# Kernel tuning notes

Measured on AMD Instinct MI355X. Metric: run time of the kernel, lower is better.

The kernel has to match this reference:

```python
import jax, jax.numpy as jnp
from jax import lax
import numpy as np

D_MODEL = 1024
BATCH = 4
SEQ = 4096
DEPTH = 4
DEC_BATCH = 8
DEC_SEQ = 8192

N_EVEN = (DEPTH + 1) // 2
N_ODD = DEPTH // 2
NORM_EPS = 1e-6
CHUNK = 64
Q_BLOCK = 128

GLA_HEADS = 4
GLA_DK = D_MODEL // 8
GLA_DV = D_MODEL // 4
GLA_LR = 16
GLA_GATE_NORM = 16.0
GLA_K_TOT = GLA_HEADS * GLA_DK
GLA_V_TOT = GLA_HEADS * GLA_DV

POOL_GROUPS = 4
POOL_WINDOWS = (2, 4, 8, 16)
POOL_DG = D_MODEL // 8
POOL_W = POOL_GROUPS * POOL_DG

MLA_HEADS = 8
MLA_NOPE = D_MODEL // 16
MLA_ROPE = D_MODEL // 32
MLA_DV = D_MODEL // 16
MLA_Q_LORA = 3 * D_MODEL // 8
MLA_KV_LORA = D_MODEL // 4
MLA_W = MLA_HEADS * MLA_DV
ROPE_THETA = 10000.0

ML_HEADS = 4
ML_DH = D_MODEL // 8
ML_W = ML_HEADS * ML_DH

E_SPLITS = (GLA_K_TOT, GLA_K_TOT, GLA_V_TOT, GLA_V_TOT, 2 * GLA_LR, POOL_W, POOL_W)
E_COLS = sum(E_SPLITS)
E_OUT = GLA_V_TOT + POOL_W
O_SPLITS = (MLA_Q_LORA, MLA_KV_LORA, MLA_ROPE, MLA_W, ML_W, ML_W, ML_W, ML_W, 4 * ML_HEADS, ML_W)
O_COLS = sum(O_SPLITS)
O_OUT = MLA_W + ML_W


F32 = jnp.float32


def rmsnorm(x, g):
    xf = x.astype(F32)
    y = xf * lax.rsqrt(jnp.mean(xf * xf, axis=-1, keepdims=True) + NORM_EPS) * g.astype(F32)
    return y.astype(x.dtype)


def head_rmsnorm(o, g):
    y = o * lax.rsqrt(jnp.mean(o * o, axis=-1, keepdims=True) + NORM_EPS) * g.astype(F32)
    B, H, S, d = y.shape
    return y.transpose(0, 2, 1, 3).reshape(B, S, H * d)


def split_cols(z, sizes):
    idx = [int(i) for i in np.cumsum(sizes)[:-1]]
    return jnp.split(z, idx, axis=-1)


def to_heads(t, n_heads):
    B, S, _ = t.shape
    return t.reshape(B, S, n_heads, -1).transpose(0, 2, 1, 3)


def flip_seq(t):
    return jnp.flip(t, axis=2)


def chunk_first(t):
    B, H, S = t.shape[:3]
    t = t.reshape(B, H, S // CHUNK, CHUNK, *t.shape[3:])
    return jnp.moveaxis(t, 2, 0)


def chunk_last(t):
    t = jnp.moveaxis(t, 0, 2)
    B, H, N, L = t.shape[:4]
    return t.reshape(B, H, N * L, *t.shape[4:])


def gla_scan(q, k, v, log_a, inclusive):
    B, H, S, dk = q.shape
    dv = v.shape[-1]
    mask = jnp.tril(jnp.ones((CHUNK, CHUNK), bool), 0 if inclusive else -1)

    def step(state, inp):
        qc, kc, vc, ac = inp
        b = jnp.cumsum(ac, axis=-2)
        b_last = b[..., -1:, :]
        qe = qc * jnp.exp(b)
        a = jnp.einsum('bhid,bhjd->bhij', qe, kc * jnp.exp(-b))
        a = jnp.where(mask, a, 0.0)
        o = jnp.einsum('bhij,bhjv->bhiv', a, vc) + jnp.einsum('bhid,bhdv->bhiv', qe, state)
        state = (jnp.exp(b_last)[..., 0, :, None] * state
                 + jnp.einsum('bhjd,bhjv->bhdv', kc * jnp.exp(b_last - b), vc))
        return state, o

    init = jnp.zeros((B, H, dk, dv), F32)
    _, o = lax.scan(step, init, (chunk_first(q), chunk_first(k), chunk_first(v), chunk_first(log_a)))
    return chunk_last(o)


def mlstm_scan(q, k, v, log_i, log_f, inclusive):
    B, H, S, dk = q.shape
    dv = v.shape[-1]
    mask = jnp.tril(jnp.ones((CHUNK, CHUNK), bool), 0 if inclusive else -1)

    def step(carry, inp):
        C, n, m = carry
        qc, kc, vc, li, lf = inp
        b = jnp.cumsum(lf, axis=-1)
        g = b[..., -1]
        d = jnp.where(mask, b[..., :, None] - b[..., None, :] + li[..., None, :], -jnp.inf)
        inter = b + m[..., None]
        m_t = jnp.maximum(inter, jnp.max(d, axis=-1))
        s = jnp.einsum('bhid,bhjd->bhij', qc, kc) * jnp.exp(d - m_t[..., None])
        e = jnp.exp(inter - m_t)
        num = jnp.einsum('bhij,bhjv->bhiv', s, vc) + e[..., None] * jnp.einsum('bhid,bhdv->bhiv', qc, C)
        den = jnp.sum(s, axis=-1) + e * jnp.einsum('bhid,bhd->bhi', qc, n)
        h = num / jnp.maximum(jnp.abs(den), jnp.exp(-m_t))[..., None]
        lw = g[..., None] - b + li
        m_new = jnp.maximum(g + m, jnp.max(lw, axis=-1))
        wk = jnp.exp(lw - m_new[..., None])
        decay = jnp.exp(g + m - m_new)
        C = decay[..., None, None] * C + jnp.einsum('bhj,bhjd,bhjv->bhdv', wk, kc, vc)
        n = decay[..., None] * n + jnp.einsum('bhj,bhjd->bhd', wk, kc)
        return (C, n, m_new), h

    init = (jnp.zeros((B, H, dk, dv), F32), jnp.zeros((B, H, dk), F32), jnp.zeros((B, H), F32))
    _, h = lax.scan(step, init, (chunk_first(q), chunk_first(k), chunk_first(v),
                                 chunk_first(log_i), chunk_first(log_f)))
    return chunk_last(h)


def multiscale_pool(u, pool_w, pool_scale):
    B, S, _ = u.shape
    ug = u.astype(F32).reshape(B, S, POOL_GROUPS, POOL_DG)
    cs = jnp.concatenate([jnp.zeros_like(ug[:, :1]), jnp.cumsum(ug, axis=1)], axis=1)
    pos = jnp.arange(S)
    outs = []
    for gi, w in enumerate(POOL_WINDOWS):
        lo = jnp.clip(pos - w // 2, 0, S)
        hi = jnp.clip(pos + w // 2, 0, S)
        csg = cs[:, :, gi]
        win_sum = jnp.take(csg, hi, axis=1) - jnp.take(csg, lo, axis=1)
        cnt = (hi - lo).astype(F32)[None, :, None]
        outs.append(win_sum / cnt - ug[:, :, gi])
    pooled = jnp.stack(outs, axis=2)
    mixed = jnp.einsum('bsgc,gcd->bsgd', pooled, pool_w.astype(F32)).reshape(B, S, POOL_W)
    return mixed * pool_scale.astype(F32)


def rope_tables(S):
    inv = ROPE_THETA ** (-jnp.arange(0, MLA_ROPE, 2, dtype=F32) / MLA_ROPE)
    ang = jnp.arange(S, dtype=F32)[:, None] * inv[None, :]
    return jnp.cos(ang), jnp.sin(ang)


def apply_rope(x, cos, sin):
    xf = x.astype(F32)
    x1, x2 = jnp.split(xf, 2, axis=-1)
    return jnp.concatenate([x1 * cos - x2 * sin, x2 * cos + x1 * sin], axis=-1).astype(x.dtype)


def mla_attention(q_nope, q_rope, k_nope, k_rope, v):
    B, S, H, _ = q_nope.shape
    scale = (MLA_NOPE + MLA_ROPE) ** -0.5
    nb = S // Q_BLOCK

    def blocks(t):
        return jnp.moveaxis(t.reshape(B, nb, Q_BLOCK, *t.shape[2:]), 1, 0)

    def attend(qs):
        qn, qr = qs
        s = (jnp.einsum('bqhd,bkhd->bhqk', qn, k_nope, preferred_element_type=F32)
             + jnp.einsum('bqhr,bkr->bhqk', qr, k_rope, preferred_element_type=F32)) * scale
        p = jax.nn.softmax(s, axis=-1)
        return jnp.einsum('bhqk,bkhd->bqhd', p.astype(v.dtype), v)

    o = lax.map(attend, (blocks(q_nope), blocks(q_rope)))
    return jnp.moveaxis(o, 0, 1).reshape(B, S, H * MLA_DV)


def even_layer(h, w_in, a_up, a_bias, gla_norm_g, pool_w, pool_scale, w_out):
    B, S, _ = h.shape
    z = h @ w_in
    q, k, v, gla_gate, a_lr, pool_u, pool_gate = split_cols(z, E_SPLITS)
    q = to_heads(q, GLA_HEADS).astype(F32) * GLA_DK ** -0.5
    k = to_heads(k, GLA_HEADS).astype(F32)
    v = to_heads(v, GLA_HEADS).astype(F32)
    lr_f, lr_b = jnp.split(a_lr, 2, axis=-1)
    log_a_f = jax.nn.log_sigmoid((lr_f @ a_up[0] + a_bias[0]).astype(F32)) / GLA_GATE_NORM
    log_a_b = jax.nn.log_sigmoid((lr_b @ a_up[1] + a_bias[1]).astype(F32)) / GLA_GATE_NORM
    log_a_f = to_heads(log_a_f, GLA_HEADS)
    log_a_b = to_heads(log_a_b, GLA_HEADS)
    o = (gla_scan(q, k, v, log_a_f, True)
         + flip_seq(gla_scan(flip_seq(q), flip_seq(k), flip_seq(v), flip_seq(log_a_b), False)))
    gla_out = head_rmsnorm(o, gla_norm_g).astype(h.dtype) * jax.nn.silu(gla_gate)
    pool_out = multiscale_pool(pool_u, pool_w, pool_scale).astype(h.dtype) * jax.nn.silu(pool_gate)
    return jnp.concatenate([gla_out, pool_out], axis=-1) @ w_out


def odd_layer(h, cos, sin, w_in, q_norm_g, q_up, kv_norm_g, kv_up, if_bias, ml_norm_g, w_out):
    B, S, _ = h.shape
    z = h @ w_in
    cq, ckv, k_rope, mla_gate, mq, mk, mv, mo, mif, ml_gate = split_cols(z, O_SPLITS)
    qh = (rmsnorm(cq, q_norm_g) @ q_up).reshape(B, S, MLA_HEADS, MLA_NOPE + MLA_ROPE)
    q_nope, q_rope = qh[..., :MLA_NOPE], qh[..., MLA_NOPE:]
    kvh = (rmsnorm(ckv, kv_norm_g) @ kv_up).reshape(B, S, MLA_HEADS, MLA_NOPE + MLA_DV)
    k_nope, v_mla = kvh[..., :MLA_NOPE], kvh[..., MLA_NOPE:]
    q_rope = apply_rope(q_rope, cos[:, None, :], sin[:, None, :])
    k_rope = apply_rope(k_rope, cos, sin)
    mla_out = mla_attention(q_nope, q_rope, k_nope, k_rope, v_mla) * jax.nn.silu(mla_gate)
    q = to_heads(mq, ML_HEADS).astype(F32)
    k = to_heads(mk, ML_HEADS).astype(F32) * ML_DH ** -0.5
    v = to_heads(mv, ML_HEADS).astype(F32)
    gates = (mif.astype(F32) + if_bias.astype(F32)).reshape(B, S, 4, ML_HEADS).transpose(2, 0, 3, 1)
    li_f, li_b = gates[0], gates[1]
    lf_f, lf_b = jax.nn.log_sigmoid(gates[2]), jax.nn.log_sigmoid(gates[3])
    hm = (mlstm_scan(q, k, v, li_f, lf_f, True)
          + flip_seq(mlstm_scan(flip_seq(q), flip_seq(k), flip_seq(v), flip_seq(li_b), flip_seq(lf_b), False)))
    ml_out = head_rmsnorm(hm, ml_norm_g) * jax.nn.sigmoid(mo.astype(F32))
    ml_out = ml_out.astype(h.dtype) * jax.nn.silu(ml_gate)
    return jnp.concatenate([mla_out.astype(h.dtype), ml_out], axis=-1) @ w_out


def trunk(x, norm_g, final_norm_g, e_w_in, e_gla_a_up, e_gla_a_bias, e_gla_norm_g, e_pool_w,
          e_pool_scale, e_w_out, o_w_in, o_q_norm_g, o_q_up, o_kv_norm_g, o_kv_up, o_if_bias,
          o_mlstm_norm_g, o_w_out):
    S = x.shape[1]
    cos, sin = rope_tables(S)
    for layer in range(DEPTH):
        h = rmsnorm(x, norm_g[layer])
        i = layer // 2
        if layer % 2 == 0:
            y = even_layer(h, e_w_in[i], e_gla_a_up[i], e_gla_a_bias[i], e_gla_norm_g[i],
                           e_pool_w[i], e_pool_scale[i], e_w_out[i])
        else:
            y = odd_layer(h, cos, sin, o_w_in[i], o_q_norm_g[i], o_q_up[i], o_kv_norm_g[i], o_kv_up[i],
                          o_if_bias[i], o_mlstm_norm_g[i], o_w_out[i])
        x = x + y.astype(x.dtype)
    return rmsnorm(x, final_norm_g)


def setup_inputs(seed: int = 0) -> dict:
    key = jax.random.key(seed)
    ks = jax.random.split(key, 24)
# ... rest of the reference not shown
```

## Files before the change

kernel.hip:

```cpp
#include <hip/hip_runtime.h>
#include <hip/hip_cooperative_groups.h>
#include <cstdio>
namespace cg = cooperative_groups;

#ifndef SINGLE_LAUNCH
#define SINGLE_LAUNCH 1
#endif
#ifndef PHMASK
#define PHMASK 0xFFFF
#endif
#define PH_ON(b) ((PHMASK >> (b)) & 1)
#ifndef PROBE_GEMM
#define PROBE_GEMM 0
#endif
#ifndef PROBE_ATTN
#define PROBE_ATTN 0
#endif
#ifndef PROBE_CHAIN
#define PROBE_CHAIN 0
#endif
#ifndef PROBE_A
#define PROBE_A 0
#endif
#ifndef PROBE_B
// ... 10 lines not shown

constexpr int T_TOK = 81920;
constexpr int T_P = 16384;
constexpr int DM = 1024;
constexpr int NE = 4128, NE_PAD = 4352;
constexpr int NO = 4272, NO_PAD = 4352;
constexpr float EPS = 1e-6f;
constexpr int NPHASE = 26;
constexpr int LDS_BYTES = 72 * 1024;

struct Params {
  const float *x_prompt, *x_sample, *norm_g, *final_norm_g, *e_w_in, *e_a_up, *e_a_bias, *e_gla_norm_g,
      *e_pool_w, *e_pool_scale, *e_w_out, *o_w_in, *o_q_norm_g, *o_q_up, *o_kv_norm_g, *o_kv_up, *o_if_bias,
      *o_ml_norm_g, *o_w_out;
  float* out;
  bf16_t *WinE, *WinO, *WoutE, *WoutO, *QupT, *KVupT, *PoolWT, *AupT;
  int* counters;
  unsigned* bar;
  float* SSQ;
  bf16_t *Qb, *Kt, *VtE, *Gb, *LRb, *PUb, *PGb, *TMP, *QEb, *KdTb;
  float* EB;
  bf16_t *CQb, *CKVb, *KRb, *MGb, *MQb, *MKb, *MKt, *MVt, *MOb, *MLGb, *NUMIf, *NUMIb, *Qa, *KNb, *VtA;
  float *MIF, *EBI, *WKg, *DENI, *DEC;
  int ph_lo, ph_hi;
};

typedef __bf16 hbf2 __attribute__((ext_vector_type(2)));
typedef float hf2 __attribute__((ext_vector_type(2)));
__device__ __forceinline__ bf16_t f2bf(float f) {
  __bf16 b = (__bf16)f;
  return __builtin_bit_cast(bf16_t, b);
}
__device__ __forceinline__ unsigned pk2bf(float a, float b) {
  hf2 v = {a, b};
  hbf2 r = __builtin_convertvector(v, hbf2);
  return __builtin_bit_cast(unsigned, r);
}
__device__ __forceinline__ float bf2f(bf16_t b) { return __uint_as_float(((unsigned)b) << 16); }
__device__ __forceinline__ f32x4 mfma16(bf16x8 a, bf16x8 b, f32x4 c) {
  return __builtin_amdgcn_mfma_f32_16x16x32_bf16(a, b, c, 0, 0, 0);
}
__device__ __forceinline__ float logsigmoidf_(float x) { return fminf(x, 0.f) - log1pf(__expf(-fabsf(x))); }
__device__ __forceinline__ float siluf_(float x) { return x / (1.f + __expf(-x)); }
__device__ __forceinline__ float sigmoidf_(float x) { return 1.f / (1.f + __expf(-x)); }
__device__ __forceinline__ int otid() { int t = threadIdx.x; asm volatile("" : "+v"(t)); return t; }
__device__ __forceinline__ float bperm(int srclane, float v) { return __int_as_float(__builtin_amdgcn_ds_bpermute(srclane << 2, __float_as_int(v))); }
__device__ __forceinline__ float sxor(float v, int m, int lane) { return bperm(lane ^ m, v); }
typedef unsigned u32x2_t __attribute__((ext_vector_type(2)));
__device__ __forceinline__ float rowmax4(float v) {
  u32x2_t r = __builtin_amdgcn_permlane16_swap(__float_as_uint(v), __float_as_uint(v), false, false);
  v = fmaxf(__uint_as_float(r[0]), __uint_as_float(r[1]));
  r = __builtin_amdgcn_permlane32_swap(__float_as_uint(v), __float_as_uint(v), false, false);
  return fmaxf(__uint_as_float(r[0]), __uint_as_float(r[1]));
}
__device__ __forceinline__ bf16x8 zero8() { bf16x8 z = {0, 0, 0, 0, 0, 0, 0, 0}; return z; }
__device__ __forceinline__ f32x4 zero4() { f32x4 z = {0.f, 0.f, 0.f, 0.f}; return z; }

__device__ __forceinline__ int seq_pos(int tok) { return tok < T_P ? (tok & 4095) : ((tok - T_P) & 8191); }
__device__ __forceinline__ const float* xrow(const float* xa, const float* xb, int tok) {
  return tok < T_P ? xa + (long)tok * DM : xb + (long)(tok - T_P) * DM;
}


#define XB_TMO      128
#define XB_XCNT(j)  (256  + 64 * (j))
#define XB_XSUB(j)  (1280 + 64 * (j))
#define XB_XGEN(j)  (2304 + 64 * (j))
#define XB_TOP      3328
#define XB_TOPGEN   3392
#define XCD_BAR_WORDS 3456
#define XB_SPIN_CAP (1u << 22)
#define LAS __attribute__((address_space(3)))
__device__ __forceinline__ unsigned xb_ld(unsigned* p) { return __hip_atomic_load(p, __ATOMIC_RELAXED, __HIP_MEMORY_SCOPE_AGENT); }
__device__ __forceinline__ unsigned xb_add(unsigned* p, unsigned v) { return __hip_atomic_fetch_add(p, v, __ATOMIC_RELAXED, __HIP_MEMORY_SCOPE_AGENT); }
__device__ __forceinline__ unsigned xb_xcc_id() { return (unsigned)__builtin_amdgcn_s_getreg((3 << 11) | 20) & 0xFu; }
#define XB_SPIN(cond, bar) do { unsigned _sp = 0; while (cond) { __builtin_amdgcn_s_sleep(1); \
    if ((++_sp & 255u) == 0u) { if (xb_ld(&(bar)[XB_TMO])) break; if (_sp > XB_SPIN_CAP) { atomicAdd(&(bar)[XB_TMO], 1u); break; } } } } while (0)
struct XcdBarrier { unsigned* bar; unsigned x; volatile LAS unsigned* st; };
__device__ __forceinline__ XcdBarrier xcd_barrier_post(unsigned* bar, volatile LAS unsigned* st) {
  XcdBarrier b; b.bar = bar; b.x = xb_xcc_id(); b.st = st;
  if (threadIdx.x == 0) (void)xb_add(&bar[XB_XCNT(b.x)], 1u);
  return b;
}
__device__ __forceinline__ void xcd_barrier_complete(unsigned* bar, unsigned x, unsigned& nloc, unsigned& nx) {
  const unsigned G = gridDim.x * gridDim.y * gridDim.z;
  unsigned sum, cnt, mine, sp = 0u;
  for (;;) {
    sum = 0u; cnt = 0u; mine = 0u;
#pragma unroll
    for (unsigned j = 0; j < 16; ++j) { const unsigned cc = xb_ld(&bar[XB_XCNT(j)]); sum += cc; cnt += (cc > 0u) ? 1u : 0u; mine = (j == x) ? cc : mine; }
    if (sum == G) break;
    __builtin_amdgcn_s_sleep(1);
    if ((++sp & 255u) == 0u) { if (xb_ld(&bar[XB_TMO])) break; if (sp > XB_SPIN_CAP) { atomicAdd(&bar[XB_TMO], 1u); break; } }
  }
  nloc = mine > 0u ? mine : 1u; nx = cnt > 0u ? cnt : 1u;
}
__device__ __forceinline__ void xcd_barrier(const XcdBarrier& b) {
  asm volatile("s_waitcnt vmcnt(0)" ::: "memory");
  __syncthreads();
  if (threadIdx.x == 0) {
    unsigned* bar = b.bar;
    __builtin_amdgcn_s_waitcnt(0);
    unsigned nloc = b.st[0], nx = b.st[1];
    if (nloc == 0u) { xcd_barrier_complete(bar, b.x, nloc, nx); b.st[0] = nloc; b.st[1] = nx; }
    const unsigned old = xb_add(&bar[XB_XSUB(b.x)], 1u);
    const unsigned gen = old / nloc;
    if (old + 1u == (gen + 1u) * nloc) {
      __builtin_amdgcn_fence(__ATOMIC_RELEASE, "agent");
      asm volatile("s_waitcnt vmcnt(0)" ::: "memory");
      const unsigned og = xb_add(&bar[XB_TOP], 1u);
      const unsigned tg = og / nx;
      if (og + 1u == (tg + 1u) * nx) xb_add(&bar[XB_TOPGEN], 1u);
      else XB_SPIN(xb_ld(&bar[XB_TOPGEN]) == tg, bar);
      __builtin_amdgcn_fence(__ATOMIC_ACQUIRE, "agent");
      xb_add(&bar[XB_XGEN(b.x)], 1u);
      asm volatile("s_waitcnt vmcnt(0)" ::: "memory");
    } else {
      XB_SPIN(xb_ld(&bar[XB_XGEN(b.x)]) == gen, bar);
      __builtin_amdgcn_fence(__ATOMIC_ACQUIRE, "agent");
      asm volatile("s_waitcnt vmcnt(0)" ::: "memory");
    }
  }
  __syncthreads();
}

__device__ __forceinline__ int colmap(int mode, int n) {
  if (mode == 1) {
    if (n < 512) return 2208 + n;
    if (n < 1024) return 1696 + (n - 512);
    if (n < 1408) return n - 1024;
    if (n < 1664) return 384 + (n - 1408);
    if (n < 2176) return 672 + (n - 1664);
    if (n < 2688) return 1184 + (n - 2176);
    if (n < 3200) return 1696 + (n - 2688);
    if (n < 3712) return 2720 + (n - 3200);
    if (n < 4224) return 3248 + (n - 3712);
    if (n < 4256) return 640 + (n - 4224);
    return 3232 + (n - 4256);
  }
  if (mode == 2) {
    if (n < 512) return (n >> 6) * 96 + (n & 63);
    const int r = n - 512;
    return (r >> 5) * 96 + 64 + (r & 31);
  }
  if (mode == 3) {
    if (n < 512) return (n >> 6) * 128 + (n & 63);
    const int r = n - 512;
    return (r >> 6) * 128 + 64 + (r & 63);
  }
  return n;
}

__device__ void prep_weight(const float* __restrict__ W, int K, int N, int Npad, const float* __restrict__ gsc,
                            bf16_t* __restrict__ out, long gtid, long gsize, int mode = 0, int Nsrc_ = 0) {
  const int Nsrc = Nsrc_ ? Nsrc_ : N;
  long total = (long)Npad * K;
  for (long idx = gtid; idx < total; idx += gsize) {
    int k = (int)(idx / Npad);
    int n = (int)(idx % Npad);
    float v = 0.f;
    if (n < N) {
      v = W[(long)k * Nsrc + colmap(mode, n)];
      if (gsc) v *= gsc[k];
    }
    out[(long)n * K + k] = f2bf(v);
  }
}

__device__ void phase_prep(const Params& p) {
  long gtid = (long)blockIdx.x * 256 + otid();
  long gsize = (long)gridDim.x * 256;
  for (int l = 0; l < 2; ++l) {
    prep_weight(p.e_w_in + (long)l * DM * NE, DM, NE, NE_PAD, p.norm_g + (2 * l) * DM, p.WinE + (long)l * NE_PAD * DM, gtid, gsize);
    prep_weight(p.o_w_in + (long)l * DM * 3760, DM, NO, NO_PAD, p.norm_g + (2 * l + 1) * DM, p.WinO + (long)l * NO_PAD * DM, gtid, gsize, 1, 3760);
    prep_weight(p.e_w_out + (long)l * 1536 * DM, 1536, DM, DM, nullptr, p.WoutE + (long)l * DM * 1536, gtid, gsize);
    prep_weight(p.o_w_out + (long)l * 1024 * DM, 1024, DM, DM, nullptr, p.WoutO + (long)l * DM * 1024, gtid, gsize);
    prep_weight(p.o_q_up + (long)l * 384 * 768, 384, 768, 768, p.o_q_norm_g + l * 384, p.QupT + (long)l * 768 * 384, gtid, gsize, 2);
    prep_weight(p.o_kv_up + (long)l * 256 * 1024, 256, 1024, 1024, p.o_kv_norm_g + l * 256, p.KVupT + (long)l * 1024 * 256, gtid, gsize, 3);
    for (int gi = 0; gi < 4; ++gi)
      prep_weight(p.e_pool_w + (long)(l * 4 + gi) * 128 * 128, 128, 128, 128, nullptr, p.PoolWT + (long)(l * 4 + gi) * 128 * 128, gtid, gsize);
    for (long idx = gtid; idx < 2 * 512 * 32; idx += gsize) {
      int r = (int)(idx & 31);
      int d = (int)((idx >> 5) & 511);
      int dir = (int)(idx >> 14);
      float v = (r < 16) ? p.e_a_up[((long)(l * 2 + dir) * 16 + r) * 512 + d] : 0.f;
      p.AupT[((long)(l * 2 + dir) * 512 + d) * 32 + r] = f2bf(v);
    }
  }
  if (gtid < 16) p.counters[gtid] = 0;
  {
    const int tid_ = otid();
    const int lane = tid_ & 63, w = tid_ >> 6;
    for (int tok = blockIdx.x * 4 + w; tok < T_TOK; tok += gridDim.x * 4) {
      const float* xp = xrow(p.x_prompt, p.x_sample, tok) + 16 * lane;
      float ssv = 0.f;
      unsigned pk[8];
#pragma unroll
      for (int i = 0; i < 4; ++i) {
        const f32x4 v = *(const f32x4*)(xp + 4 * i);
        ssv += v[0] * v[0] + v[1] * v[1] + v[2] * v[2] + v[3] * v[3];
        pk[2 * i] = pk2bf(v[0], v[1]);
        pk[2 * i + 1] = pk2bf(v[2], v[3]);
      }
      uint4 o0, o1;
      o0.x = pk[0]; o0.y = pk[1]; o0.z = pk[2]; o0.w = pk[3];
      o1.x = pk[4]; o1.y = pk[5]; o1.z = pk[6]; o1.w = pk[7];
      *(uint4*)(p.TMP + (size_t)tok * DM + 16 * lane) = o0;
      *(uint4*)(p.TMP + (size_t)tok * DM + 16 * lane + 8) = o1;
#pragma unroll
      for (int d = 1; d < 64; d <<= 1) ssv += sxor(ssv, d, lane);
      if (lane < 8) p.SSQ[(size_t)tok * 8 + lane] = (lane == 0) ? ssv : 0.f;
    }
  }
}

constexpr int G_LD = 40;
constexpr int G_BUF = (128 + 256) * G_LD;

template <int AMODE, int NI, class Epi>
__device__ __forceinline__ void gemm_phase(int Mtiles, int Ntiles, int K, const bf16_t* __restrict__ Bt, const float* ssq, const float* unused_,
                           const bf16_t* A1, int ld1, int K1, const bf16_t* A2, int ld2, const Epi& epi, char* smem) {
  bf16_t* sbase = (bf16_t*)smem;
  float* sR = (float*)(smem + 70144);
  const int tid = otid(), lane = tid & 63, w = tid >> 6, c = lane & 15, g = lane >> 4;
  const int wm = w >> 1, wn = w & 1;
  const int nk = K / 32;
  const int xcd = blockIdx.x & 7, lb0 = blockIdx.x >> 3, nlb = gridDim.x >> 3;
  const int mper = Mtiles >> 3;
  for (int lt = lb0; lt < mper * Ntiles; lt += nlb) {
    const int mt = xcd * mper + lt / Ntiles, nt = lt % Ntiles;
    constexpr int BN = 32 * NI;
    const int m0 = mt * 128, n0 = nt * BN;
    f32x4 acc[4][NI];
#pragma unroll
    for (int i = 0; i < 4; ++i)
#pragma unroll
      for (int j = 0; j < NI; ++j) acc[i][j] = zero4();
    float ss[2] = {0.f, 0.f};
    bf16x8 ra0[2], ra1[2];
    bf16x8 rb0[NI / 2], rb1[NI / 2];
    const unsigned boff = (unsigned)(tid >> 2) * K + 8 * (tid & 3);
    const bf16_t* bbase = Bt + (size_t)n0 * K;
#define G_LOAD(RA, RB, KT)                                                                          \
  {                                                                                                 \
    const int k0_ = (KT) * 32;                                                                      \
    const bf16_t* base_;                                                                            \
    int ld_;                                                                                        \
    if (k0_ < K1) { base_ = A1 + (size_t)m0 * ld1 + k0_; ld_ = ld1; }                               \
    else { base_ = A2 + (size_t)m0 * ld2 + (k0_ - K1); ld_ = ld2; }                                 \
    _Pragma("unroll") for (int i = 0; i < 2; ++i)                                                   \
      RA[i] = *(const bf16x8*)(base_ + (unsigned)((tid >> 2) + 64 * i) * ld_ + 8 * (tid & 3));      \
    _Pragma("unroll") for (int i = 0; i < NI / 2; ++i)                                              \
      RB[i] = *(const bf16x8*)(bbase + k0_ + boff + (unsigned)(64 * i) * K);                        \
  }
#define G_STORE(RA, RB, BUF)                                                                        \
  {                                                                                                 \
    bf16_t* sA_ = sbase + (BUF) * G_BUF;                                                            \
    bf16_t* sB_ = sA_ + 128 * G_LD;                                                                 \
    _Pragma("unroll") for (int i = 0; i < 2; ++i) {                                                 \
      bf16x8 v = RA[i];                                                                             \
      if constexpr (AMODE == 2) {                                                                   \
        _Pragma("unroll") for (int e = 0; e < 8; ++e) {                                             \
          float f = bf2f((bf16_t)v[e]);                                                             \
          ss[i] += f * f;                                                                           \
        }                                                                                           \
      }                                                                                             \
      *(bf16x8*)(sA_ + ((tid >> 2) + 64 * i) * G_LD + 8 * (tid & 3)) = v;                           \
    }                                                                                               \
    _Pragma("unroll") for (int i = 0; i < NI / 2; ++i)                                              \
      *(bf16x8*)(sB_ + ((tid >> 2) + 64 * i) * G_LD + 8 * (tid & 3)) = RB[i];                       \
  }
#define G_COMPUTE(BUF)                                                                              \
  {                                                                                                 \
    const bf16_t* sA_ = sbase + (BUF) * G_BUF;                                                      \
    const bf16_t* sB_ = sA_ + 128 * G_LD;                                                           \
    bf16x8 af[4];                                                                                   \
    _Pragma("unroll") for (int mi = 0; mi < 4; ++mi)                                                \
      af[mi] = *(const bf16x8*)(sA_ + (wm * 64 + mi * 16 + c) * G_LD + g * 8);                      \
    bf16x8 bq[2];                                                                                   \
    bq[0] = *(const bf16x8*)(sB_ + (wn * (16 * NI) + c) * G_LD + g * 8);                            \
    _Pragma("unroll") for (int ni = 0; ni < NI; ++ni) {                                             \
      if (ni + 1 < NI)                                                                              \
        bq[(ni + 1) & 1] = *(const bf16x8*)(sB_ + (wn * (16 * NI) + (ni + 1) * 16 + c) * G_LD + g * 8); \
      _Pragma("unroll") for (int mi = 0; mi < 4; ++mi) acc[mi][ni] = mfma16(af[mi], bq[ni & 1], acc[mi][ni]); \
    }                                                                                               \
  }
    __syncthreads();
    if constexpr (AMODE == 3) {
      if (tid < 128) {
        const f32x4 p0 = *(const f32x4*)(ssq + (size_t)(m0 + tid) * 8);
        const f32x4 p1 = *(const f32x4*)(ssq + (size_t)(m0 + tid) * 8 + 4);
        const float sv = (p0[0] + p0[1]) + (p0[2] + p0[3]) + (p1[0] + p1[1]) + (p1[2] + p1[3]);
        sR[tid] = rsqrtf(sv * (1.f / 1024.f) + EPS);
      }
    }
    G_LOAD(ra0, rb0, 0)
    G_LOAD(ra1, rb1, 1)
    G_STORE(ra0, rb0, 0)
    __syncthreads();
    for (int kt = 0; kt < nk; kt += 2) {
      G_LOAD(ra0, rb0, min(kt + 2, nk - 1))
      G_COMPUTE(0)
      G_STORE(ra1, rb1, 1)
      __syncthreads();
      G_LOAD(ra1, rb1, min(kt + 3, nk - 1))
      G_COMPUTE(1)
      if (kt + 2 < nk) G_STORE(ra0, rb0, 0)
      __syncthreads();
    }
    if constexpr (AMODE == 2) {
#pragma unroll
      for (int i = 0; i < 2; ++i) {
        float sv = ss[i];
        sv += sxor(sv, 1, lane); sv += sxor(sv, 2, lane);
        if ((tid & 3) == 0) sR[(tid >> 2) + 64 * i] = rsqrtf(sv / (float)K + EPS);
      }
      __syncthreads();
    }
    if constexpr (Epi::staged) {
      bf16_t* sT = sbase;
      const float esc = epi.scale();
      const bool tr = epi.transposed(n0);
      if (tr) {
#pragma unroll
        for (int mi = 0; mi < 4; ++mi) {
          const int row = wm * 64 + mi * 16 + 4 * g;
          const float r0 = sR[row] * esc, r1 = sR[row + 1] * esc, r2 = sR[row + 2] * esc, r3 = sR[row + 3] * esc;
#pragma unroll
          for (int ni = 0; ni < NI; ++ni) {
            uint2 o;
            o.x = pk2bf(acc[mi][ni][0] * r0, acc[mi][ni][1] * r1);
            o.y = pk2bf(acc[mi][ni][2] * r2, acc[mi][ni][3] * r3);
            *(uint2*)(sT + (wn * (16 * NI) + ni * 16 + c) * 136 + row) = o;
          }
        }
      } else {
#pragma unroll
        for (int mi = 0; mi < 4; ++mi) {
          const int row = wm * 64 + mi * 16 + 4 * g;
          const float r0 = sR[row] * esc, r1 = sR[row + 1] * esc, r2 = sR[row + 2] * esc, r3 = sR[row + 3] * esc;
#pragma unroll
          for (int ni = 0; ni < NI; ++ni) {
// ... 800 lines not shown
      {
        bf16x8 kr0 = *(const bf16x8*)(sK + (32 * half + c) * 104 + 64 + 8 * g);
        bf16x8 kr1 = *(const bf16x8*)(sK + (32 * half + 16 + c) * 104 + 64 + 8 * g);
#pragma unroll
        for (int nt = 0; nt < 4; ++nt) {
          bf16x8 qr = *(const bf16x8*)(sQr + ((w * 4 + nt) * 64 + lane) * 8);
          st[0][nt] = mfma16(kr0, qr, st[0][nt]);
          st[1][nt] = mfma16(kr1, qr, st[1][nt]);
        }
      }
      __builtin_amdgcn_sched_barrier(0);
      bf16x8 pb[4];
#pragma unroll
      for (int nt = 0; nt < 4; ++nt) {
        float mx = -1e30f;
#pragma unroll
        for (int k4 = 0; k4 < 2; ++k4)
#pragma unroll
          for (int j = 0; j < 4; ++j) mx = fmaxf(mx, st[k4][nt][j]);
        mx = rowmax4(mx);
        const float mn = fmaxf(mrun[nt], mx);
        const float alpha = __builtin_amdgcn_exp2f(mrun[nt] - mn);
        mrun[nt] = mn;
        float psum = 0.f;
#pragma unroll
        for (int k4 = 0; k4 < 2; ++k4)
#pragma unroll
          for (int j = 0; j < 4; ++j) {
            float pv = __builtin_amdgcn_exp2f(st[k4][nt][j] - mn);
            st[k4][nt][j] = pv;
            psum += pv;
          }
        lrun[nt] = lrun[nt] * alpha + psum;
#pragma unroll
        for (int vt = 0; vt < 4; ++vt) ot[vt][nt] = ot[vt][nt] * alpha;
        typedef __attribute__((ext_vector_type(4))) unsigned u32x4;
        u32x4 pk;
        pk[0] = pk2bf(st[0][nt][0], st[0][nt][1]);
        pk[1] = pk2bf(st[0][nt][2], st[0][nt][3]);
        pk[2] = pk2bf(st[1][nt][0], st[1][nt][1]);
        pk[3] = pk2bf(st[1][nt][2], st[1][nt][3]);
        pb[nt] = __builtin_bit_cast(bf16x8, pk);
      }
      __builtin_amdgcn_sched_barrier(0);
#pragma unroll
      for (int vt = 0; vt < 4; ++vt) {
        us4 lo = *(const us4*)(sVt + (16 * vt + c) * 72 + 32 * half + 4 * g);
        us4 hi = *(const us4*)(sVt + (16 * vt + c) * 72 + 32 * half + 16 + 4 * g);
        bf16x8 av;
#pragma unroll
        for (int e = 0; e < 4; ++e) { av[e] = (short)lo[e]; av[4 + e] = (short)hi[e]; }
#pragma unroll
        for (int nt = 0; nt < 4; ++nt) ot[vt][nt] = mfma16(av, pb[nt], ot[vt][nt]);
      }
    }
  }
#pragma unroll
  for (int nt = 0; nt < 4; ++nt) {
    float lt = lrun[nt];
    lt += sxor(lt, 16, lane);
    lt += sxor(lt, 32, lane);
    const float inv = 1.f / lt;
    const long tok = qrow0 + 16 * nt + c;
#pragma unroll
    for (int vt = 0; vt < 4; ++vt) {
      bf16_t* gp = p.MGb + tok * 512 + head * 64 + 16 * vt + 4 * g;
      us4 gt = *(const us4*)gp;
      us4 o;
#pragma unroll
      for (int j = 0; j < 4; ++j) o[j] = f2bf(ot[vt][nt][j] * inv * siluf_(bf2f(gt[j])));
      if (!dry) *(us4*)gp = o;
    }
  }
}

__device__ void phase_gla_combine(const Params& p, int li, bool dry = false) {
  const int tid_ = otid(); const int lane = tid_ & 63, w = tid_ >> 6;
  for (int tok = blockIdx.x * 4 + w; tok < T_TOK; tok += gridDim.x * 4) {
    const bf16_t* tp = p.TMP + (long)tok * 1024 + 16 * lane;
    bf16_t* gp = p.Gb + (long)tok * 1024 + 16 * lane;
    bf16x8 o0 = *(const bf16x8*)tp, o1 = *(const bf16x8*)(tp + 8);
    bf16x8 g0 = *(const bf16x8*)gp, g1 = *(const bf16x8*)(gp + 8);
    float ov[16], gv[16];
#pragma unroll
    for (int e = 0; e < 8; ++e) {
      ov[e] = bf2f((bf16_t)o0[e]); ov[8 + e] = bf2f((bf16_t)o1[e]);
      gv[e] = bf2f((bf16_t)g0[e]); gv[8 + e] = bf2f((bf16_t)g1[e]);
    }
    float ss = 0.f;
#pragma unroll
    for (int e = 0; e < 16; ++e) ss += ov[e] * ov[e];
    ss += sxor(ss, 1, lane); ss += sxor(ss, 2, lane); ss += sxor(ss, 4, lane); ss += sxor(ss, 8, lane);
    const float rs = rsqrtf(ss * (1.f / 256.f) + EPS);
    const float* ng = p.e_gla_norm_g + li * 256 + ((16 * lane) & 255);
    bf16x8 r0, r1;
#pragma unroll
    for (int e = 0; e < 8; ++e) {
      r0[e] = (short)f2bf(ov[e] * rs * ng[e] * siluf_(gv[e]));
      r1[e] = (short)f2bf(ov[8 + e] * rs * ng[8 + e] * siluf_(gv[8 + e]));
    }
    if (!dry) { *(bf16x8*)gp = r0;
    *(bf16x8*)(gp + 8) = r1; }
  }
}

__device__ void phase_ml_combine(const Params& p, int li, bool dry = false) {
  const int tid_ = otid(); const int lane = tid_ & 63, w = tid_ >> 6;
  for (int tok = blockIdx.x * 4 + w; tok < T_TOK; tok += gridDim.x * 4) {
    const long off = (long)tok * 512 + 8 * lane;
    bf16x8 hv = *(const bf16x8*)(p.NUMIf + off);
    bf16x8 hb = *(const bf16x8*)(p.NUMIb + off);
    bf16x8 mo = *(const bf16x8*)(p.MOb + off);
    bf16x8 mg = *(const bf16x8*)(p.MLGb + off);
    float hf[8];
    float ss = 0.f;
#pragma unroll
    for (int e = 0; e < 8; ++e) { hf[e] = bf2f((bf16_t)hv[e]) + bf2f((bf16_t)hb[e]); ss += hf[e] * hf[e]; }
    ss += sxor(ss, 1, lane); ss += sxor(ss, 2, lane); ss += sxor(ss, 4, lane); ss += sxor(ss, 8, lane);
    const float rs = rsqrtf(ss * (1.f / 128.f) + EPS);
    const float* ng = p.o_ml_norm_g + li * 128 + ((8 * lane) & 127);
    bf16x8 r;
#pragma unroll
    for (int e = 0; e < 8; ++e)
      r[e] = (short)f2bf(hf[e] * rs * ng[e] * sigmoidf_(bf2f((bf16_t)mo[e])) * siluf_(bf2f((bf16_t)mg[e])));
    if (!dry) *(bf16x8*)(p.MLGb + off) = r;
  }
}

__device__ void phase_final(const Params& p, bool dry = false) {
  const int tid_ = otid(); const int lane = tid_ & 63, w = tid_ >> 6;
  for (int tok = blockIdx.x * 4 + w; tok < T_TOK; tok += gridDim.x * 4) {
    float* xp = p.out + (long)tok * DM;
    float4 v[4];
    float ss = 0.f;
#pragma unroll
    for (int i = 0; i < 4; ++i) {
      v[i] = *(const float4*)(xp + 4 * lane + 256 * i);
      ss += v[i].x * v[i].x + v[i].y * v[i].y + v[i].z * v[i].z + v[i].w * v[i].w;
    }
#pragma unroll
    for (int d = 1; d < 64; d <<= 1) ss += sxor(ss, d, lane);
    const float rs = rsqrtf(ss * (1.f / 1024.f) + EPS);
#pragma unroll
    for (int i = 0; i < 4; ++i) {
      float4 gq = *(const float4*)(p.final_norm_g + 4 * lane + 256 * i);
      float4 o;
      o.x = v[i].x * rs * gq.x; o.y = v[i].y * rs * gq.y; o.z = v[i].z * rs * gq.z; o.w = v[i].w * rs * gq.w;
      if (!dry) *(float4*)(xp + 4 * lane + 256 * i) = o;
    }
  }
}

__device__ void run_phase(const Params& p, int ph, char* smem) {
  if (ph == 0) { if (PH_ON(0)) phase_prep(p); return; }
  if (ph == NPHASE - 1) { if (PROBE_B) phase_final(p, true); if (PH_ON(11)) phase_final(p); return; }
  const int q = ph - 1;
  const int layer = (q < 5) ? 0 : (q < 12) ? 1 : (q < 17) ? 2 : 3;
  const int sub = (q < 5) ? q : (q < 12) ? q - 5 : (q < 17) ? q - 12 : q - 17;
  const int li = layer >> 1;
  const float* xa = (layer == 0) ? p.x_prompt : p.out;
  const float* xb = (layer == 0) ? p.x_sample : p.out + (long)T_P * DM;
  if ((layer & 1) == 0) {
    if (sub == 0) {
      EpiEvenIn e{p.Qb, p.Kt, p.VtE, p.Gb, p.LRb, p.PUb, p.PGb};
      if (PH_ON(1)) gemm_phase<3, 8>(T_TOK / 128, NE_PAD / 256, DM, p.WinE + (long)li * NE_PAD * DM, p.SSQ, nullptr, p.TMP, DM, DM, p.TMP, DM, e, smem);
    } else if (sub == 1) {
#if PROBE_A
      for (int item = blockIdx.x; item < 5120; item += gridDim.x) gla_intra_item(p, li, item, smem, true);
#endif
#if PROBE_B
      for (int item = blockIdx.x; item < 5120; item += gridDim.x) pool_item(p, li, item, smem, true);
#endif
      for (int item = blockIdx.x; item < 5120 + 5120; item += gridDim.x) {
        if (item < 5120) { if (PH_ON(2)) gla_intra_item(p, li, item, smem); }
        else { if (PH_ON(3)) pool_item(p, li, item - 5120, smem); }
      }
    } else if (sub == 2) {
      for (int rep = PROBE_CHAIN ? 0 : 1; rep < 2; ++rep)
      for (int item = blockIdx.x; item < 384; item += gridDim.x)
        if (PH_ON(2)) gla_chain_item(p, li, item, smem, rep == 0);
    } else if (sub == 3) {
      if (PROBE_B) phase_gla_combine(p, li, true);
      if (PH_ON(4)) phase_gla_combine(p, li);
    } else {
      EpiOut e{xa, xb, p.out, false, p.NUMIf, p.SSQ};
      if (PH_ON(5)) gemm_phase<1, 8>(T_TOK / 128, DM / 256, 1536, p.WoutE + (long)li * DM * 1536, nullptr, nullptr, p.Gb, 1024, 1024, p.PGb, 512, e, smem);
    }
  } else {
    if (sub == 0) {
      EpiOddIn e{p.CQb, p.CKVb, p.KRb, p.MGb, p.MQb, p.MKb, p.MKt, p.MVt, p.MOb, p.MLGb, p.MIF};
      if (PH_ON(6)) gemm_phase<3, 8>(T_TOK / 128, NO_PAD / 256, DM, p.WinO + (long)li * NO_PAD * DM, p.SSQ, nullptr, p.NUMIf, DM, DM, p.NUMIf, DM, e, smem);
    } else if (sub == 1) {
      for (int rep = 0; rep < 1 + PROBE_A; ++rep)
      for (int item = blockIdx.x; item < 5120; item += gridDim.x)
        if (PH_ON(8)) ml_intra_item(p, li, item, smem);
    } else if (sub == 2) {
      for (int rep = PROBE_MLCHAIN ? 0 : 1; rep < 2; ++rep)
      for (int item = blockIdx.x; item < 384; item += gridDim.x)
        if (PH_ON(8)) ml_chain_item(p, li, item, smem, rep == 0);
    } else if (sub == 3) {
      if (PROBE_B) phase_ml_combine(p, li, true);
      if (PH_ON(10)) phase_ml_combine(p, li);
    } else if (sub == 4) {
      EpiQUp eq{p.Qa};
      if (PH_ON(7)) gemm_phase<2, 4>(T_TOK / 128, 768 / 128, 384, p.QupT + (long)li * 768 * 384, nullptr, nullptr, p.CQb, 384, 384, p.CQb, 384, eq, smem);
      EpiKVUp ek{p.KNb, p.VtA};
      if (PH_ON(7)) gemm_phase<2, 4>(T_TOK / 128, 1024 / 128, 256, p.KVupT + (long)li * 1024 * 256, nullptr, nullptr, p.CKVb, 256, 256, p.CKVb, 256, ek, smem);
    } else if (sub == 5) {
      __shared__ int s_item;
      for (;;) {
        __syncthreads();
        if (threadIdx.x == 0) s_item = atomicAdd(p.counters + li * 8 + (blockIdx.x & 7), 1);
        __syncthreads();
        const int item = s_item;
        if (item >= 320) break;
        if (PH_ON(9)) attn_item(p, (blockIdx.x & 7) * 320 + item, smem);
      }
    } else {
      EpiOut e{xa, xb, p.out, false, (layer == 3) ? nullptr : p.TMP, p.SSQ};
      if (PH_ON(5)) gemm_phase<1, 8>(T_TOK / 128, DM / 256, 1024, p.WoutO + (long)li * DM * 1024, nullptr, nullptr, p.MGb, 512, 512, p.MLGb, 512, e, smem);
    }
  }
}

__global__ void __launch_bounds__(256, 2) mega_kernel(Params p) {
  extern __shared__ __attribute__((aligned(16))) char smem[];
  cg::grid_group grid = cg::this_grid();
  __shared__ uint4 xb_words;
  if (threadIdx.x == 0) xb_words = make_uint4(0u, 0u, 0u, 0u);
  __syncthreads();
  XcdBarrier xb = xcd_barrier_post(p.bar, (volatile LAS unsigned*)&xb_words);
  for (int ph = p.ph_lo; ph < p.ph_hi; ++ph) {
    if (ph > p.ph_lo) {
      if (ph == p.ph_lo + 1) grid.sync();
      else xcd_barrier(xb);
    }
    run_phase(p, ph, smem);
  }
}

extern "C" void kernel_launch(void* const* d_in, const int* in_sizes, int n_in, void* d_out, int out_size, void* d_ws,
                              size_t ws_size, hipStream_t stream) {
  static int grid_blocks = 0;
  if (!grid_blocks) {
    int dev = 0, cus = 0, per_cu = 0;
    hipGetDevice(&dev);
    hipDeviceGetAttribute(&cus, hipDeviceAttributeMultiprocessorCount, dev);
    hipFuncSetAttribute((const void*)mega_kernel, hipFuncAttributeMaxDynamicSharedMemorySize, LDS_BYTES);
    hipOccupancyMaxActiveBlocksPerMultiprocessor(&per_cu, (const void*)mega_kernel, 256, LDS_BYTES);
    if (per_cu < 1) per_cu = 1;
    if (per_cu > 2) per_cu = 2;
    grid_blocks = cus * per_cu;
    fprintf(stderr, "kernel_launch: cus %d per_cu %d grid %d ws %zu\n", cus, per_cu, grid_blocks, ws_size);
  }
  Params p{};
  const float** pin = (const float**)&p;
  for (int i = 0; i < 19; ++i) pin[i] = (const float*)d_in[i];
  p.out = (float*)d_out;
  char* ws = (char*)d_ws;
  size_t off = 0;
  auto take = [&](size_t bytes) { char* r = ws + off; off += (bytes + 255) & ~(size_t)255; return r; };
  p.WinE = (bf16_t*)take((size_t)2 * NE_PAD * DM * 2);
  p.WinO = (bf16_t*)take((size_t)2 * NO_PAD * DM * 2);
  p.WoutE = (bf16_t*)take((size_t)2 * DM * 1536 * 2);
  p.WoutO = (bf16_t*)take((size_t)2 * DM * 1024 * 2);
  p.QupT = (bf16_t*)take((size_t)2 * 768 * 384 * 2);
  p.KVupT = (bf16_t*)take((size_t)2 * 1024 * 256 * 2);
  p.PoolWT = (bf16_t*)take((size_t)2 * 4 * 128 * 128 * 2);
  p.AupT = (bf16_t*)take((size_t)2 * 2 * 512 * 32 * 2);
  p.counters = (int*)take(256);
  p.bar = (unsigned*)take((size_t)XCD_BAR_WORDS * 4);
  p.SSQ = (float*)take((size_t)T_TOK * 8 * 4);
  const size_t act0 = off;
  const size_t T = T_TOK;
  p.Gb = (bf16_t*)take(T * 1024 * 2);
  p.PGb = (bf16_t*)take(T * 512 * 2);
  p.Qb = (bf16_t*)take(T * 512 * 2);
  p.Kt = (bf16_t*)take(T * 512 * 2);
  p.QEb = (bf16_t*)take(T * 512 * 2);
  p.KdTb = (bf16_t*)take(T * 512 * 2);
  p.EB = (float*)take((size_t)2 * 1280 * 512 * 4);
  p.VtE = (bf16_t*)take(T * 1024 * 2);
  p.LRb = (bf16_t*)take(T * 32 * 2);
  p.PUb = (bf16_t*)take(T * 512 * 2);
  p.TMP = (bf16_t*)take(T * 1024 * 2);
  const size_t even_end = off;
  off = act0;
  p.MGb = (bf16_t*)take(T * 512 * 2);
  p.MLGb = (bf16_t*)take(T * 512 * 2);
  p.CQb = (bf16_t*)take(T * 384 * 2);
  p.CKVb = (bf16_t*)take(T * 256 * 2);
  p.KRb = (bf16_t*)take(T * 32 * 2);
  const size_t r2 = off;
  p.MQb = (bf16_t*)take(T * 512 * 2);
  p.MKb = (bf16_t*)take(T * 512 * 2);
  p.MKt = (bf16_t*)take(T * 512 * 2);
  p.MVt = (bf16_t*)take(T * 512 * 2);
  p.MOb = (bf16_t*)take(T * 512 * 2);
  p.NUMIf = (bf16_t*)take(T * 512 * 2);
  p.NUMIb = (bf16_t*)take(T * 512 * 2);
  p.MIF = (float*)take(T * 16 * 4);
  p.EBI = (float*)take(T * 8 * 4);
  p.WKg = (float*)take(T * 8 * 4);
  p.DENI = (float*)take(T * 8 * 4);
  p.DEC = (float*)take((size_t)8 * 1280 * 4);
  const size_t r2_end = off;
  off = r2;
  p.Qa = (bf16_t*)take(T * 768 * 2);
  p.KNb = (bf16_t*)take(T * 512 * 2);
  p.VtA = (bf16_t*)take(T * 512 * 2);
  if (off < r2_end) off = r2_end;
  const size_t odd_end = off;
  const size_t need = even_end > odd_end ? even_end : odd_end;
  if (need > ws_size) {
    fprintf(stderr, "kernel_launch: workspace too small: need %zu have %zu\n", need, ws_size);
    return;
  }
  hipMemsetAsync(p.bar, 0, (size_t)XCD_BAR_WORDS * 4, stream);
#if SINGLE_LAUNCH
  p.ph_lo = 0;
  p.ph_hi = NPHASE;
  void* args[] = {&p};
  hipError_t e = hipLaunchCooperativeKernel((const void*)mega_kernel, dim3(grid_blocks), dim3(256), args, LDS_BYTES, stream);
  if (e != hipSuccess) fprintf(stderr, "cooperative launch failed: %s (grid %d)\n", hipGetErrorString(e), grid_blocks);
#else
  for (int ph = 0; ph < NPHASE; ++ph) {
    p.ph_lo = ph;
    p.ph_hi = ph + 1;
    hipLaunchKernelGGL(mega_kernel, dim3(grid_blocks), dim3(256), LDS_BYTES, stream, p);
  }
#endif
}
```

Measured before the change: 16.44 ms.

## Tile weight-prep transpose through LDS and overlap pooling with GLA chain phase

Weight preparation now transposes 64x64 tiles through shared memory, so both the fp32 reads and the bf16 writes are coalesced instead of strided scattered stores. The pooling mixer work moves out of the GLA intra-chunk phase into the chain phase. There, the first 384 blocks each run one chain item and then every block pulls pooling items from an atomic work counter. This is meant to fill idle blocks during the short serial chain step, at the cost of atomic contention and a reliance on counters reset during prep.

```diff
diff --git a/kernel.hip b/kernel.hip
--- a/kernel.hip
+++ b/kernel.hip
@@ -186,33 +186,47 @@
 }
 
 __device__ void prep_weight(const float* __restrict__ W, int K, int N, int Npad, const float* __restrict__ gsc,
-                            bf16_t* __restrict__ out, long gtid, long gsize, int mode = 0, int Nsrc_ = 0) {
+                            bf16_t* __restrict__ out, char* smem, int mode = 0, int Nsrc_ = 0) {
   const int Nsrc = Nsrc_ ? Nsrc_ : N;
-  long total = (long)Npad * K;
-  for (long idx = gtid; idx < total; idx += gsize) {
-    int k = (int)(idx / Npad);
-    int n = (int)(idx % Npad);
-    float v = 0.f;
-    if (n < N) {
-      v = W[(long)k * Nsrc + colmap(mode, n)];
-      if (gsc) v *= gsc[k];
-    }
-    out[(long)n * K + k] = f2bf(v);
-  }
-}
-
-__device__ void phase_prep(const Params& p) {
+  const int tid = otid();
+  float* sT = (float*)smem;
+  const int tn = Npad >> 6, tk = K >> 6;
+  for (int tile = blockIdx.x; tile < tn * tk; tile += gridDim.x) {
+    const int n0 = (tile / tk) << 6, k0 = (tile % tk) << 6;
+    __syncthreads();
+#pragma unroll 4
+    for (int i = 0; i < 16; ++i) {
+      const int idx = tid + 256 * i;
+      const int kk = idx >> 6, nn = idx & 63;
+      float v = 0.f;
+      if (n0 + nn < N) {
+        v = W[(size_t)(k0 + kk) * Nsrc + colmap(mode, n0 + nn)];
+        if (gsc) v *= gsc[k0 + kk];
+      }
+      sT[nn * 65 + kk] = v;
+    }
+    __syncthreads();
+#pragma unroll 4
+    for (int i = 0; i < 16; ++i) {
+      const int idx = tid + 256 * i;
+      const int nn = idx >> 6, kk = idx & 63;
+      out[(size_t)(n0 + nn) * K + k0 + kk] = f2bf(sT[nn * 65 + kk]);
+    }
+  }
+}
+
+__device__ void phase_prep(const Params& p, char* smem) {
   long gtid = (long)blockIdx.x * 256 + otid();
   long gsize = (long)gridDim.x * 256;
   for (int l = 0; l < 2; ++l) {
-    prep_weight(p.e_w_in + (long)l * DM * NE, DM, NE, NE_PAD, p.norm_g + (2 * l) * DM, p.WinE + (long)l * NE_PAD * DM, gtid, gsize);
-    prep_weight(p.o_w_in + (long)l * DM * 3760, DM, NO, NO_PAD, p.norm_g + (2 * l + 1) * DM, p.WinO + (long)l * NO_PAD * DM, gtid, gsize, 1, 3760);
-    prep_weight(p.e_w_out + (long)l * 1536 * DM, 1536, DM, DM, nullptr, p.WoutE + (long)l * DM * 1536, gtid, gsize);
-    prep_weight(p.o_w_out + (long)l * 1024 * DM, 1024, DM, DM, nullptr, p.WoutO + (long)l * DM * 1024, gtid, gsize);
-    prep_weight(p.o_q_up + (long)l * 384 * 768, 384, 768, 768, p.o_q_norm_g + l * 384, p.QupT + (long)l * 768 * 384, gtid, gsize, 2);
-    prep_weight(p.o_kv_up + (long)l * 256 * 1024, 256, 1024, 1024, p.o_kv_norm_g + l * 256, p.KVupT + (long)l * 1024 * 256, gtid, gsize, 3);
+    prep_weight(p.e_w_in + (long)l * DM * NE, DM, NE, NE_PAD, p.norm_g + (2 * l) * DM, p.WinE + (long)l * NE_PAD * DM, smem);
+    prep_weight(p.o_w_in + (long)l * DM * 3760, DM, NO, NO_PAD, p.norm_g + (2 * l + 1) * DM, p.WinO + (long)l * NO_PAD * DM, smem, 1, 3760);
+    prep_weight(p.e_w_out + (long)l * 1536 * DM, 1536, DM, DM, nullptr, p.WoutE + (long)l * DM * 1536, smem);
+    prep_weight(p.o_w_out + (long)l * 1024 * DM, 1024, DM, DM, nullptr, p.WoutO + (long)l * DM * 1024, smem);
+    prep_weight(p.o_q_up + (long)l * 384 * 768, 384, 768, 768, p.o_q_norm_g + l * 384, p.QupT + (long)l * 768 * 384, smem, 2);
+    prep_weight(p.o_kv_up + (long)l * 256 * 1024, 256, 1024, 1024, p.o_kv_norm_g + l * 256, p.KVupT + (long)l * 1024 * 256, smem, 3);
     for (int gi = 0; gi < 4; ++gi)
-      prep_weight(p.e_pool_w + (long)(l * 4 + gi) * 128 * 128, 128, 128, 128, nullptr, p.PoolWT + (long)(l * 4 + gi) * 128 * 128, gtid, gsize);
+      prep_weight(p.e_pool_w + (long)(l * 4 + gi) * 128 * 128, 128, 128, 128, nullptr, p.PoolWT + (long)(l * 4 + gi) * 128 * 128, smem);
     for (long idx = gtid; idx < 2 * 512 * 32; idx += gsize) {
       int r = (int)(idx & 31);
       int d = (int)((idx >> 5) & 511);
@@ -221,7 +235,7 @@
       p.AupT[((long)(l * 2 + dir) * 512 + d) * 32 + r] = f2bf(v);
     }
   }
-  if (gtid < 16) p.counters[gtid] = 0;
+  if (gtid < 32) p.counters[gtid] = 0;
   {
     const int tid_ = otid();
     const int lane = tid_ & 63, w = tid_ >> 6;
@@ -1328,7 +1342,7 @@
 }
 
 __device__ void run_phase(const Params& p, int ph, char* smem) {
-  if (ph == 0) { if (PH_ON(0)) phase_prep(p); return; }
+  if (ph == 0) { if (PH_ON(0)) phase_prep(p, smem); return; }
   if (ph == NPHASE - 1) { if (PROBE_B) phase_final(p, true); if (PH_ON(11)) phase_final(p); return; }
   const int q = ph - 1;
   const int layer = (q < 5) ? 0 : (q < 12) ? 1 : (q < 17) ? 2 : 3;
@@ -1341,20 +1355,19 @@
       EpiEvenIn e{p.Qb, p.Kt, p.VtE, p.Gb, p.LRb, p.PUb, p.PGb};
       if (PH_ON(1)) gemm_phase<3, 8>(T_TOK / 128, NE_PAD / 256, DM, p.WinE + (long)li * NE_PAD * DM, p.SSQ, nullptr, p.TMP, DM, DM, p.TMP, DM, e, smem);
     } else if (sub == 1) {
-#if PROBE_A
-      for (int item = blockIdx.x; item < 5120; item += gridDim.x) gla_intra_item(p, li, item, smem, true);
-#endif
-#if PROBE_B
-      for (int item = blockIdx.x; item < 5120; item += gridDim.x) pool_item(p, li, item, smem, true);
-#endif
-      for (int item = blockIdx.x; item < 5120 + 5120; item += gridDim.x) {
-        if (item < 5120) { if (PH_ON(2)) gla_intra_item(p, li, item, smem); }
-        else { if (PH_ON(3)) pool_item(p, li, item - 5120, smem); }
-      }
+      for (int item = blockIdx.x; item < 5120; item += gridDim.x)
+        if (PH_ON(2)) gla_intra_item(p, li, item, smem);
     } else if (sub == 2) {
-      for (int rep = PROBE_CHAIN ? 0 : 1; rep < 2; ++rep)
-      for (int item = blockIdx.x; item < 384; item += gridDim.x)
-        if (PH_ON(2)) gla_chain_item(p, li, item, smem, rep == 0);
+      __shared__ int s_pitem;
+      if ((int)blockIdx.x < 384) { if (PH_ON(2)) gla_chain_item(p, li, blockIdx.x, smem, false); }
+      for (;;) {
+        __syncthreads();
+        if (threadIdx.x == 0) s_pitem = atomicAdd(p.counters + 16 + li, 1);
+        __syncthreads();
+        const int item = s_pitem;
+        if (item >= 5120) break;
+        if (PH_ON(3)) pool_item(p, li, item, smem);
+      }
     } else if (sub == 3) {
       if (PROBE_B) phase_gla_combine(p, li, true);
       if (PH_ON(4)) phase_gla_combine(p, li);
```

Result: faster. 16.00 ms (-2.7%).
